# Optimization experiments

Measured on AMD Instinct MI355X. Metric: run time of the kernel, lower is better.

The kernel has to match this reference:

```python
import math
import jax
import jax.numpy as jnp
from jax import lax

D_MODEL = 2048
BATCH = 4
SEQ = 2048
DEPTH = 4
DEC_BATCH = 32
DEC_SEQ = 64
PAST_LEN = 2048

CHUNK = 64
N_MIXERS = 3
N_LAYERS_A = (DEPTH + 2) // 3
N_LAYERS_B = (DEPTH + 1) // 3
N_LAYERS_C = DEPTH // 3
DEEPNORM_ALPHA = (2.0 * DEPTH) ** 0.25
DEEPNORM_BETA = (8.0 * DEPTH) ** -0.25
LN_EPS = 1e-5
RMS_EPS = 1e-6
NEG_INF = -1e30

SSM_GROUP = 16
SSM_GROUPS = D_MODEL // SSM_GROUP
SSM_STATE = 64
SSM_DT_MIN = 1e-3
SSM_DT_MAX = 1e-1

N_HEADS_B = 16
HEAD_DIM_B = D_MODEL // N_HEADS_B
LEFT_CHUNKS = 8
BAND_CHUNKS = LEFT_CHUNKS + 1
BAND_ROWS_MAX = LEFT_CHUNKS * CHUNK
MAX_REL_DIST = 128

N_HEADS_C = 16
HGRN_KDIM = D_MODEL // N_HEADS_C
HGRN_VDIM = D_MODEL // N_HEADS_C
HGRN_BLOCK = 16

D_FF = 4 * D_MODEL

BAND_ROWS = min(BAND_ROWS_MAX, PAST_LEN)


def layer_norm(x, g, b):
    xf = x.astype(jnp.float32)
    mu = jnp.mean(xf, axis=-1, keepdims=True)
    var = jnp.mean(jnp.square(xf - mu), axis=-1, keepdims=True)
    y = (xf - mu) * lax.rsqrt(var + LN_EPS) * g.astype(jnp.float32) + b.astype(jnp.float32)
    return y.astype(x.dtype)


def sq_relu_mlp(x, w1, w2):
    return jnp.square(jax.nn.relu(x @ w1)) @ w2


def _linear_combine(e1, e2):
    a1, h1 = e1
    a2, h2 = e2
    return a1 * a2, a2 * h1 + h2


def s5_mixer(x, h0_re, h0_im, a_re, a_im, log_dt, b_re, b_im, c_re, c_im, d_skip, w_out, w_gate):
    n, t, _ = x.shape
    f32 = jnp.float32
    u = x.astype(f32).reshape(n, t, SSM_GROUPS, SSM_GROUP)
    lam = lax.complex(a_re.astype(f32), a_im.astype(f32))
    dt = jnp.exp(log_dt.astype(f32))[:, None]
    a_bar = jnp.exp(lam * dt)
    b_bar = ((a_bar - 1.0) / lam)[..., None] * lax.complex(b_re.astype(f32), b_im.astype(f32))
    c = lax.complex(c_re.astype(f32), c_im.astype(f32))
    bu = jnp.einsum('gpq,ntgq->ntgp', b_bar, u.astype(jnp.complex64))
    a_seq = jnp.broadcast_to(a_bar, (1, t) + a_bar.shape)
    a_cum, h = lax.associative_scan(_linear_combine, (a_seq, bu), axis=1)
    if h0_re is not None:
        h0 = lax.complex(h0_re.astype(f32), h0_im.astype(f32))
        h = h + a_cum * h0[:, None]
    y = jnp.real(jnp.einsum('gqp,ntgp->ntgq', c, h)) + d_skip.astype(f32).reshape(SSM_GROUPS, SSM_GROUP) * u
    y = jax.nn.gelu(y.reshape(n, t, D_MODEL)).astype(x.dtype)
    out = (y @ w_out) * jax.nn.sigmoid(y @ w_gate)
    h_last = h[:, -1]
    return out.astype(x.dtype), jnp.real(h_last), jnp.imag(h_last)


def _rel_bias(table, qpos, kpos):
    rel = jnp.clip(qpos[:, None] - kpos[None, :], -MAX_REL_DIST, MAX_REL_DIST) + MAX_REL_DIST
    return table.astype(jnp.float32)[:, rel]


def _qkv_heads(x, w_qkv):
    n, t, _ = x.shape
    q, k, v = jnp.split(x @ w_qkv, 3, axis=-1)
    shp = (n, t, N_HEADS_B, HEAD_DIM_B)
    return q.reshape(shp), k.reshape(shp), v.reshape(shp)


def chunk_attn_prompt(x, w_qkv, rel_table, w_o):
    n, t, _ = x.shape
    nc = t // CHUNK
    q, k, v = _qkv_heads(x, w_qkv)
    cshape = (n, nc, CHUNK, N_HEADS_B, HEAD_DIM_B)
    pad = jnp.zeros((n, LEFT_CHUNKS, CHUNK, N_HEADS_B, HEAD_DIM_B), k.dtype)
    kp = jnp.concatenate([pad, k.reshape(cshape)], axis=1)
    vp = jnp.concatenate([pad, v.reshape(cshape)], axis=1)
    band = jnp.arange(nc)[:, None] + jnp.arange(BAND_CHUNKS)[None, :]
    kb = kp[:, band].reshape(n, nc, BAND_CHUNKS * CHUNK, N_HEADS_B, HEAD_DIM_B)
    vb = vp[:, band].reshape(n, nc, BAND_CHUNKS * CHUNK, N_HEADS_B, HEAD_DIM_B)
    valid = jnp.repeat(band >= LEFT_CHUNKS, CHUNK, axis=1)
    bias = _rel_bias(rel_table, jnp.arange(CHUNK), jnp.arange(BAND_CHUNKS * CHUNK) - LEFT_CHUNKS * CHUNK)
    s = jnp.einsum('ncqhd,nckhd->nchqk', q.reshape(cshape), kb, preferred_element_type=jnp.float32)
    s = s * (HEAD_DIM_B ** -0.5) + bias[None, None]
    s = jnp.where(valid[None, :, None, None, :], s, NEG_INF)
    p = jax.nn.softmax(s, axis=-1).astype(v.dtype)
    o = jnp.einsum('nchqk,nckhd->ncqhd', p, vb)
    y = o.reshape(n, t, D_MODEL) @ w_o
    rows = min(BAND_ROWS_MAX, t)
    return y, k[:, t - rows:], v[:, t - rows:]


def chunk_attn_sample(x, k_cache, v_cache, w_qkv, rel_table, w_o):
    n, t, _ = x.shape
    rows = k_cache.shape[1]
    q, k, v = _qkv_heads(x, w_qkv)
    kk = jnp.concatenate([k_cache.astype(k.dtype), k], axis=1)
    vv = jnp.concatenate([v_cache.astype(v.dtype), v], axis=1)
    kpos = jnp.concatenate([jnp.arange(rows) - rows, jnp.arange(t)])
    bias = _rel_bias(rel_table, jnp.arange(t), kpos)
    s = jnp.einsum('nqhd,nkhd->nhqk', q, kk, preferred_element_type=jnp.float32) * (HEAD_DIM_B ** -0.5) + bias[None]
    p = jax.nn.softmax(s, axis=-1).astype(v.dtype)
    o = jnp.einsum('nhqk,nkhd->nqhd', p, vv)
    return o.reshape(n, t, D_MODEL) @ w_o, k, v


def hgrn2_mixer(x, s0, w_in, lb, norm_g, w_o):
    n, t, _ = x.shape
    f32 = jnp.float32
    q, f_logit, i_val, g = jnp.split(x @ w_in, 4, axis=-1)
    lbf = lb.astype(f32)
    f = lbf + (1.0 - lbf) * jax.nn.sigmoid(f_logit.astype(f32))
    log_f = jnp.log(f)
    k = 1.0 - f
    pad = (-t) % HGRN_BLOCK
    tp = t + pad
    nb = tp // HGRN_BLOCK

    def blocks(a):
        a = jnp.pad(a.astype(f32), ((0, 0), (0, pad), (0, 0)))
        return a.reshape(n, nb, HGRN_BLOCK, N_HEADS_C, -1).transpose(1, 0, 2, 3, 4)

    qb, kb, vb, lfb = blocks(q), blocks(k), blocks(i_val), blocks(log_f)
    if s0 is None:
        s0 = jnp.zeros((n, N_HEADS_C, HGRN_KDIM, HGRN_VDIM), f32)
    else:
        s0 = s0.astype(f32)
    tril = jnp.tril(jnp.ones((HGRN_BLOCK, HGRN_BLOCK), dtype=bool))
    mid = HGRN_BLOCK // 2

    def step(s, blk):
        qc, kc, vc, lfc = blk
        bcum = jnp.cumsum(lfc, axis=1)
        ref = bcum[:, mid - 1:mid]
        intra = jnp.einsum('nthk,nshk->nhts', qc * jnp.exp(bcum - ref), kc * jnp.exp(ref - bcum))
        intra = jnp.where(tril, intra, 0.0)
        o = jnp.einsum('nhts,nshv->nthv', intra, vc) + jnp.einsum('nthk,nhkv->nthv', qc * jnp.exp(bcum), s)
        blast = bcum[:, -1:]
        s_new = s * jnp.exp(blast[:, 0])[..., None] + jnp.einsum('nshk,nshv->nhkv', kc * jnp.exp(blast - bcum), vc)
        return s_new, o

    s_fin, o = lax.scan(step, s0, (qb, kb, vb, lfb))
    o = o.transpose(1, 0, 2, 3, 4).reshape(n, tp, N_HEADS_C, HGRN_VDIM)[:, :t]
    o = o * lax.rsqrt(jnp.mean(jnp.square(o), axis=-1, keepdims=True) + RMS_EPS) * norm_g.astype(f32)
    o = (o.reshape(n, t, D_MODEL) * jax.nn.silu(g.astype(f32))).astype(x.dtype)
    return o @ w_o, s_fin


def setup_inputs(seed: int = 0) -> dict:
    key = jax.random.key(seed)
    keys = jax.random.split(key, 32)
    counter = iter(range(32))
    f32 = jnp.float32

    def nrm(shape, scale):
        return scale * jax.random.normal(keys[next(counter)], shape, f32)

    d_inv = D_MODEL ** -0.5
    x_prompt = nrm((BATCH, SEQ, D_MODEL), 1.0)
    x_sample = nrm((DEC_BATCH, DEC_SEQ, D_MODEL), 1.0)
    state_ssm_re = nrm((N_LAYERS_A, DEC_BATCH, SSM_GROUPS, SSM_STATE), 0.1)
    state_ssm_im = nrm((N_LAYERS_A, DEC_BATCH, SSM_GROUPS, SSM_STATE), 0.1)
    cache_attn_k = nrm((N_LAYERS_B, DEC_BATCH, BAND_ROWS, N_HEADS_B, HEAD_DIM_B), 1.0)
    cache_attn_v = nrm((N_LAYERS_B, DEC_BATCH, BAND_ROWS, N_HEADS_B, HEAD_DIM_B), 1.0)
    state_hgrn = nrm((N_LAYERS_C, DEC_BATCH, N_HEADS_C, HGRN_KDIM, HGRN_VDIM), 0.5)

    n_idx = jnp.arange(SSM_STATE, dtype=f32)
    ssm_a_re = -0.5 + nrm((N_LAYERS_A, SSM_GROUPS, SSM_STATE), 0.01)
    ssm_a_im = math.pi * n_idx + nrm((N_LAYERS_A, SSM_GROUPS, SSM_STATE), 0.01)
    ssm_log_dt = jax.random.uniform(keys[next(counter)], (N_LAYERS_A, SSM_GROUPS), f32,
                                    math.log(SSM_DT_MIN), math.log(SSM_DT_MAX))
    ssm_b_re = nrm((N_LAYERS_A, SSM_GROUPS, SSM_STATE, SSM_GROUP), SSM_GROUP ** -0.5)
    ssm_b_im = nrm((N_LAYERS_A, SSM_GROUPS, SSM_STATE, SSM_GROUP), SSM_GROUP ** -0.5)
    ssm_c_re = nrm((N_LAYERS_A, SSM_GROUPS, SSM_GROUP, SSM_STATE), 0.5)
    ssm_c_im = nrm((N_LAYERS_A, SSM_GROUPS, SSM_GROUP, SSM_STATE), 0.5)
    ssm_d = nrm((N_LAYERS_A, D_MODEL), 1.0)
    ssm_w_out = nrm((N_LAYERS_A, D_MODEL, D_MODEL), d_inv * DEEPNORM_BETA)
    ssm_w_gate = nrm((N_LAYERS_A, D_MODEL, D_MODEL), d_inv)

    qkv_scale = jnp.concatenate([jnp.ones((2 * D_MODEL,), f32), jnp.full((D_MODEL,), DEEPNORM_BETA, f32)])
    attn_w_qkv = nrm((N_LAYERS_B, D_MODEL, 3 * D_MODEL), d_inv) * qkv_scale
    attn_rel_bias = nrm((N_LAYERS_B, N_HEADS_B, 2 * MAX_REL_DIST + 1), 0.1)
    attn_w_o = nrm((N_LAYERS_B, D_MODEL, D_MODEL), d_inv * DEEPNORM_BETA)

    in_scale = jnp.concatenate([jnp.ones((2 * D_MODEL,), f32), jnp.full((D_MODEL,), DEEPNORM_BETA, f32),
                                jnp.ones((D_MODEL,), f32)])
    hgrn_w_in = nrm((N_LAYERS_C, D_MODEL, 4 * D_MODEL), d_inv) * in_scale
    hgrn_lb_logits = nrm((DEPTH, D_MODEL), 0.1)
    hgrn_norm_g = 1.0 + nrm((N_LAYERS_C, HGRN_VDIM), 0.01)
    hgrn_w_o = nrm((N_LAYERS_C, D_MODEL, D_MODEL), d_inv * DEEPNORM_BETA)

    ln_mix_g = 1.0 + nrm((DEPTH, D_MODEL), 0.01)
    ln_mix_b = nrm((DEPTH, D_MODEL), 0.01)
    ln_ffn_g = 1.0 + nrm((DEPTH, D_MODEL), 0.01)
    ln_ffn_b = nrm((DEPTH, D_MODEL), 0.01)
    ffn_w1 = nrm((DEPTH, D_MODEL, D_FF), d_inv * DEEPNORM_BETA)
    ffn_w2 = nrm((DEPTH, D_FF, D_MODEL), D_FF ** -0.5 * DEEPNORM_BETA)

    return {
        'x_prompt': x_prompt, 'x_sample': x_sample,
        'state_ssm_re': state_ssm_re, 'state_ssm_im': state_ssm_im,
        'cache_attn_k': cache_attn_k, 'cache_attn_v': cache_attn_v,
        'state_hgrn': state_hgrn,
        'ssm_a_re': ssm_a_re, 'ssm_a_im': ssm_a_im, 'ssm_log_dt': ssm_log_dt,
        'ssm_b_re': ssm_b_re, 'ssm_b_im': ssm_b_im, 'ssm_c_re': ssm_c_re, 'ssm_c_im': ssm_c_im,
# ... rest of the reference not shown
```

## Files before the change

kernel.hip:

```cpp
#include <hip/hip_runtime.h>
#include <cstdio>
#include <cstdint>

#define LAS __attribute__((address_space(3)))
typedef unsigned short bf16_t;
typedef short bf16x8 __attribute__((ext_vector_type(8)));
typedef float f32x4 __attribute__((ext_vector_type(4)));
typedef float f32x2 __attribute__((ext_vector_type(2)));
typedef unsigned u32x4 __attribute__((ext_vector_type(4)));
typedef unsigned u32x2 __attribute__((ext_vector_type(2)));

constexpr int D = 2048, SEQ = 2048, NB = 4, DB = 32, DSEQ = 64, FF = 8192;
constexpr int MP = NB * SEQ, MS = DB * DSEQ, M = MP + MS;
constexpr int NG = 128, NP = 64, NQ = 16;
constexpr int NH = 16, HD = 128;
constexpr float ALPHA = 1.6817928305074290f;
constexpr float LN_EPS = 1e-5f, RMS_EPS = 1e-6f;
constexpr size_t O_YP = 0, O_YS = O_YP + (size_t)MP * D, O_SRP = O_YS + (size_t)MS * D, O_SIP = O_SRP + 2 * NB * NG * NP,
                 O_KP = O_SIP + 2 * NB * NG * NP, O_VP = O_KP + (size_t)NB * 512 * D, O_HP = O_VP + (size_t)NB * 512 * D,
                 O_SRS = O_HP + (size_t)NB * NH * 128 * 128, O_SIS = O_SRS + 2 * DB * NG * NP, O_KS = O_SIS + 2 * DB * NG * NP,
                 O_VS = O_KS + (size_t)MS * D, O_HS = O_VS + (size_t)MS * D, O_END = O_HS + (size_t)DB * NH * 128 * 128;

constexpr size_t MiB = 1u << 20;
constexpr size_t WS_CTL = 0;
constexpr size_t WS_WSSM = 1 * MiB;
constexpr size_t WS_WQKV = WS_WSSM + 32 * MiB;
constexpr size_t WS_WAO = WS_WQKV + 24 * MiB;
constexpr size_t WS_WHIN = WS_WAO + 8 * MiB;
constexpr size_t WS_WHO = WS_WHIN + 32 * MiB;
constexpr size_t WS_WF1 = WS_WHO + 8 * MiB;
constexpr size_t WS_WF2 = WS_WF1 + 128 * MiB;
constexpr size_t WS_X = WS_WF2 + 128 * MiB;
constexpr size_t WS_XB = WS_X + 80 * MiB;
constexpr size_t WS_Z = WS_XB + 40 * MiB;
constexpr size_t WS_H = WS_Z + 80 * MiB;
constexpr size_t WS_Y = WS_H + 160 * MiB;
constexpr size_t WS_PAR = WS_Y + 40 * MiB;
constexpr size_t WS_SCR = WS_PAR + 8 * MiB;
constexpr size_t WS_END = WS_SCR + 252 * MiB;
constexpr size_t SCR_PART = 200 * MiB;
constexpr size_t PAR_ABAR = 0;
constexpr size_t PAR_BBAR = PAR_ABAR + 2 * NG * NP * 2 * 4;
constexpr size_t PAR_LB = PAR_BBAR + (size_t)2 * NG * NP * NQ * 2 * 4;
constexpr size_t PAR_BFRAG = PAR_LB + D * 4;
constexpr size_t PAR_CFRAG = PAR_BFRAG + (size_t)2 * NG * 8 * 64 * 16;
constexpr size_t PAR_END = PAR_CFRAG + (size_t)2 * NG * 4 * 64 * 16;
static_assert(PAR_END <= 8 * MiB, "params region");

__device__ __forceinline__ unsigned f2bf(float f) { unsigned u = __builtin_bit_cast(unsigned, f); return (u + 0x7fffu + ((u >> 16) & 1u)) >> 16; }
typedef __bf16 bf16x2_t __attribute__((ext_vector_type(2)));
__device__ __forceinline__ unsigned pk2(float lo, float hi) { const f32x2 v = {lo, hi}; return __builtin_bit_cast(unsigned, __builtin_convertvector(v, bf16x2_t)); }
typedef _Float16 f16x2_t __attribute__((ext_vector_type(2)));
__device__ __forceinline__ unsigned pkh2(float lo, float hi) { const f32x2 v = {lo, hi}; return __builtin_bit_cast(unsigned, __builtin_convertvector(v, f16x2_t)); }
__device__ __forceinline__ f32x2 uph2(unsigned w) { return __builtin_convertvector(__builtin_bit_cast(f16x2_t, w), f32x2); }
__device__ __forceinline__ float bf2f(bf16_t b) { return __builtin_bit_cast(float, (unsigned)b << 16); }
__device__ __forceinline__ float sigmoidf_(float x) { return __builtin_amdgcn_rcpf(1.0f + __expf(-x)); }
__device__ __forceinline__ float gelu_tanh(float x) { const float t = 1.5957691216057308f * (x + 0.044715f * x * x * x); return x * __builtin_amdgcn_rcpf(1.0f + __expf(-t)); }

__device__ __forceinline__ int tid_fresh() { int t = threadIdx.x; asm volatile("" : "+v"(t)); return t; }
namespace pg8 {
constexpr int BM = 256, BK = 64, HALF = 128, HTB = HALF * BK * 2, STAGE_BYTES = 8 * HTB, NXCD = 8, WGM = 8;
__host__ __device__ __forceinline__ int lds_byte(int r, int c) { const int st = (r >> 4) * 2 + (c >> 5), rr = r & 15, cc = c & 31, ob = rr * 64 + cc * 2; return st * 1024 + (ob ^ (((ob >> 9) & 1) << 5)); }
__host__ __device__ __forceinline__ void stage_rc(int b, int& R, int& C) { const int st = b / 1024, sb = b % 1024, swz = sb ^ (((sb >> 9) & 1) << 5); R = (st >> 1) * 16 + swz / 64; C = (st & 1) * 32 + (swz % 64) / 2; }
__host__ __device__ __forceinline__ int perm32(int rho) { const int n = rho >> 4, i = rho & 15; return 8 * (i >> 2) + 4 * n + (i & 3); }

struct Unit { int pm, pn, k0, nt, part; };
struct Gemm { const bf16_t* A; const bf16_t* Bt; int lda, ldb; };

struct StaticOrder {
    int nM, nN, nwg, G, c, nt;
    __host__ __device__ void init(int M_, int N_, int K_, int G_, int c_) { nM = M_ / BM; nN = N_ / BM; nwg = nM * nN; G = G_; c = c_; nt = K_ / BK; }
    __host__ __device__ bool next(int i, Unit& u) const {
        const long L = (long)i * G + c; if (L >= nwg) return false;
        int wgid = (int)L; { const int q = nwg / NXCD, r = nwg % NXCD, xcd = wgid % NXCD, off = wgid / NXCD; wgid = (xcd < r ? xcd * (q + 1) : r * (q + 1) + (xcd - r) * q) + off; }
        const int nig = WGM * nN, gid = wgid / nig, fm = gid * WGM, gsz = (nM - fm) < WGM ? (nM - fm) : WGM;
        u.pm = fm + ((wgid % nig) % gsz); u.pn = (wgid % nig) / gsz; u.k0 = 0; u.nt = nt; u.part = 0; return true;
    }
    __device__ __forceinline__ void a_ready(const Unit&) const {}
    __device__ __forceinline__ void done(const Unit&) const {}
};

struct BStatOrder {
    int x, j, tpx, nM, nt;
    __host__ __device__ void init(int M_, int N_, int K_, int c_) { x = c_ & 7; j = c_ >> 3; tpx = N_ / BM / 8; nM = M_ / BM; nt = K_ / BK; }
    __host__ __device__ bool next(int r, Unit& u) const {
        const int q = r * 32 + j; if (q >= nM * tpx) return false;
        u.pm = q / tpx; u.pn = x * tpx + (q - u.pm * tpx); u.k0 = 0; u.nt = nt; u.part = 0; return true;
    }
    __device__ __forceinline__ void a_ready(const Unit&) const {}
    __device__ __forceinline__ void done(const Unit&) const {}
};
struct SplitOrder {
    int x, i, ntf;
    __host__ __device__ void init(int K_, int c_) { x = c_ & 7; i = c_ >> 3; ntf = K_ / BK; }
    __host__ __device__ bool next(int r, Unit& u) const {
        const int gidx = 4 * x + (i >> 3);
        if (r == 0) { u.pm = gidx; u.pn = i & 7; u.k0 = 0; u.nt = ntf; u.part = 0; return true; }
        if (r == 1) { const int part = gidx & 3; u.pm = 32 + (gidx >> 2); u.pn = i & 7; u.nt = ntf >> 2; u.k0 = part * (ntf >> 2) * BK; u.part = part; return true; }
        return false;
    }
    __device__ __forceinline__ void a_ready(const Unit&) const {}
    __device__ __forceinline__ void done(const Unit&) const {}
};
__device__ __forceinline__ unsigned cvt_pk_bf16(float lo, float hi) { return pk2(lo, hi); }

template <class Epi, class Sched, bool ABLK = false, bool ALIGN_EPI = true, bool SP2 = true>
__device__ __forceinline__ void gemm_phase(LAS unsigned char* lds, const Gemm g, const Sched& S, const Epi& E) {
    const int tid = tid_fresh(), wid = __builtin_amdgcn_readfirstlane(tid >> 6), lane = tid & 63, wr = wid >> 2, wc = wid & 3, fr = lane & 15, fq = lane >> 4;
    unsigned voffA[2], voffB[2];
#pragma unroll
    for (int i = 0; i < 2; ++i) { int R, C; stage_rc(tid * 16 + i * 8192, R, C); const int r32 = Epi::PERM ? perm32(R & 31) : (R & 31);
        const int Rb = Epi::ADJ ? 64 * (R >> 5) + r32 : (R & ~31) + r32;
        voffA[i] = (unsigned)(R * (ABLK ? 64 : g.lda) + C) * 2u; voffB[i] = (unsigned)(Rb * g.ldb + C) * 2u; }
    const size_t kstep = (size_t)(BK * 2);
    const size_t hstepA = (size_t)HALF * (ABLK ? 64 : g.lda) * 2, hstepB = (size_t)(Epi::ADJ ? 32 : HALF) * g.ldb * 2;
    const size_t tstepB = (size_t)BM * g.ldb * 2;
    const unsigned ldsw = (unsigned)wid * 1024u;
    const int aoff = lds_byte(wr * 64 + fr, fq * 8), boff = lds_byte(wc * 32 + fr, fq * 8);
#define PG8_SA(b, h) (((b) * 2 + (h)) * HTB)
#define PG8_SB(b, h) ((4 + (b) * 2 + (h)) * HTB)
#define PG8_STAGE(bufoff, gbase, voff) do { _Pragma("unroll") for (int _i = 0; _i < 2; ++_i) \
        __builtin_amdgcn_global_load_lds((const unsigned*)((const char*)(gbase) + (voff)[_i]), (LAS unsigned*)(lds + (bufoff) + ldsw + _i * 8192), 16, 0, 0); } while (0)
#define PG8_LDA(dst, b, h) do { _Pragma("unroll") for (int m = 0; m < 4; ++m) _Pragma("unroll") for (int k = 0; k < 2; ++k) dst[m][k] = *(const LAS bf16x8*)(lds + PG8_SA(b, h) + aoff + m * 2048 + k * 1024); } while (0)
#define PG8_LDB(dst, b, h) do { _Pragma("unroll") for (int n = 0; n < 2; ++n) _Pragma("unroll") for (int k = 0; k < 2; ++k) dst[n][k] = *(const LAS bf16x8*)(lds + PG8_SB(b, h) + boff + n * 2048 + k * 1024); } while (0)
#define PG8_MMA(ai, bj, At, Bt) do { __builtin_amdgcn_s_setprio(1); _Pragma("unroll") for (int m = 0; m < 4; ++m) _Pragma("unroll") for (int n = 0; n < 2; ++n) _Pragma("unroll") for (int k = 0; k < 2; ++k) \
        acc[ai][bj][m][n] = __builtin_amdgcn_mfma_f32_16x16x32_bf16(Bt[n][k], At[m][k], acc[ai][bj][m][n], 0, 0, 0); __builtin_amdgcn_s_setprio(0); } while (0)
#define PG8_WAIT_V(n) asm volatile("s_waitcnt vmcnt(" #n ")" ::: "memory")
#define PG8_WAIT_L(n) asm volatile("s_waitcnt lgkmcnt(" #n ")" ::: "memory")
#define PG8_BAR __builtin_amdgcn_s_barrier()
#define PG8_SCHED __builtin_amdgcn_sched_barrier(0)
    Unit cur, nxt; int ui = 0;
    if (!S.next(0, cur)) return;
    f32x4 acc[2][2][4][2];
#pragma unroll
    for (int a = 0; a < 2; ++a)
#pragma unroll
        for (int b = 0; b < 2; ++b)
#pragma unroll
            for (int m = 0; m < 4; ++m)
#pragma unroll
                for (int n = 0; n < 2; ++n) acc[a][b][m][n] = (f32x4){0.f, 0.f, 0.f, 0.f};
    bf16x8 At[4][2], B0[2][2], B1[2][2];
    auto a_unit = [&](const Unit& u) -> const char* { return ABLK ? (const char*)g.A + (size_t)u.pm * ((size_t)g.lda / 64) * 32768 : (const char*)g.A + (size_t)u.pm * 2 * hstepA; };
    auto a_tile = [&](const char* ub, int tau) -> const char* { return ub + (size_t)tau * (ABLK ? (size_t)32768 : kstep); };
    const char* uA = a_unit(cur); int tbA = cur.k0 / BK;
    const char* cA = a_tile(uA, tbA); const char* cB = (const char*)g.Bt + (size_t)cur.pn * tstepB + (size_t)cur.k0 * 2;
    S.a_ready(cur);
    if constexpr (SP2) {
        PG8_STAGE(PG8_SB(0, 0), cB, voffB); PG8_STAGE(PG8_SB(0, 1), cB + hstepB, voffB); PG8_STAGE(PG8_SA(0, 0), cA, voffA); PG8_STAGE(PG8_SA(0, 1), cA + hstepA, voffA);
        if (wr == 1) PG8_BAR;
        PG8_WAIT_V(2); PG8_BAR;
        PG8_STAGE(PG8_SB(1, 0), cB + kstep, voffB); PG8_STAGE(PG8_SA(1, 0), a_tile(uA, tbA + 1), voffA); PG8_STAGE(PG8_SB(1, 1), cB + hstepB + kstep, voffB);
        PG8_WAIT_V(6); PG8_BAR;
    } else {
        PG8_STAGE(PG8_SB(0, 0), cB, voffB); PG8_STAGE(PG8_SA(0, 0), cA, voffA); PG8_STAGE(PG8_SB(0, 1), cB + hstepB, voffB); PG8_STAGE(PG8_SA(0, 1), cA + hstepA, voffA);
        if (wr == 1) PG8_BAR;
        PG8_WAIT_V(4); PG8_BAR;
        PG8_STAGE(PG8_SB(1, 0), cB + kstep, voffB); PG8_STAGE(PG8_SA(1, 0), a_tile(uA, tbA + 1), voffA); PG8_STAGE(PG8_SB(1, 1), cB + hstepB + kstep, voffB);
        PG8_WAIT_V(6); PG8_BAR;
    }
    for (;;) {
        const bool has_next = S.next(ui + 1, nxt);
        const int nt = cur.nt;
        const char* nuA = has_next ? a_unit(nxt) : uA; const int ntbA = has_next ? nxt.k0 / BK : tbA; const char* nB = has_next ? (const char*)g.Bt + (size_t)nxt.pn * tstepB + (size_t)nxt.k0 * 2 : cB;
        for (int t = 0; t < nt; t += 2) {
            const bool last = (t == nt - 2);
            const char* a1 = a_tile(uA, tbA + t + 1);
            const char* a2 = last ? a_tile(nuA, ntbA) : a_tile(uA, tbA + t + 2); const char* b2 = last ? nB : cB + (size_t)(t + 2) * kstep;
            const char* a3 = last ? a_tile(nuA, ntbA + 1) : a_tile(uA, tbA + t + 3); const char* b3 = b2 + kstep;
            if (last && has_next) S.a_ready(nxt);
            if constexpr (SP2) {
            PG8_LDB(B0, 0, 0); PG8_LDB(B1, 0, 1); PG8_SCHED; PG8_LDA(At, 0, 0); PG8_STAGE(PG8_SA(1, 1), a1 + hstepA, voffA);
            PG8_WAIT_V(8); PG8_WAIT_L(0); PG8_BAR; PG8_MMA(0, 0, At, B0); PG8_MMA(0, 1, At, B1); PG8_BAR; PG8_SCHED;
            PG8_LDA(At, 0, 1); PG8_STAGE(PG8_SB(0, 0), b2, voffB); PG8_STAGE(PG8_SB(0, 1), b2 + hstepB, voffB); PG8_STAGE(PG8_SA(0, 0), a2, voffA);
            PG8_WAIT_V(8); PG8_WAIT_L(0); PG8_BAR; PG8_MMA(1, 0, At, B0); PG8_MMA(1, 1, At, B1); PG8_BAR; PG8_SCHED;
            PG8_LDB(B0, 1, 0); PG8_LDB(B1, 1, 1); PG8_SCHED; PG8_LDA(At, 1, 0); PG8_STAGE(PG8_SA(0, 1), a2 + hstepA, voffA);
            PG8_WAIT_V(8); PG8_WAIT_L(0); PG8_BAR; PG8_MMA(0, 0, At, B0); PG8_MMA(0, 1, At, B1); PG8_BAR; PG8_SCHED;
            PG8_LDA(At, 1, 1); PG8_STAGE(PG8_SB(1, 0), b3, voffB); PG8_STAGE(PG8_SB(1, 1), b3 + hstepB, voffB); PG8_STAGE(PG8_SA(1, 0), a3, voffA);
            PG8_WAIT_V(8); PG8_WAIT_L(0); PG8_BAR; PG8_MMA(1, 0, At, B0); PG8_MMA(1, 1, At, B1); PG8_BAR; PG8_SCHED;
            } else {
            PG8_LDB(B0, 0, 0); PG8_SCHED; PG8_LDA(At, 0, 0); PG8_STAGE(PG8_SA(1, 1), a1 + hstepA, voffA);
            PG8_WAIT_L(8); PG8_BAR; PG8_WAIT_L(0); PG8_MMA(0, 0, At, B0); PG8_BAR; PG8_SCHED;
            PG8_LDB(B1, 0, 1); PG8_STAGE(PG8_SB(0, 0), b2, voffB);
            PG8_BAR; PG8_WAIT_L(0); PG8_MMA(0, 1, At, B1); PG8_BAR;
            PG8_LDA(At, 0, 1); PG8_STAGE(PG8_SA(0, 0), a2, voffA);
            PG8_BAR; PG8_WAIT_L(0); PG8_MMA(1, 0, At, B0); PG8_BAR; PG8_SCHED;
            PG8_STAGE(PG8_SB(0, 1), b2 + hstepB, voffB);
            PG8_WAIT_V(6); PG8_BAR; PG8_MMA(1, 1, At, B1); PG8_BAR;
            PG8_LDB(B0, 1, 0); PG8_SCHED; PG8_LDA(At, 1, 0); PG8_STAGE(PG8_SA(0, 1), a2 + hstepA, voffA);
            PG8_WAIT_L(8); PG8_BAR; PG8_WAIT_L(0); PG8_MMA(0, 0, At, B0); PG8_BAR; PG8_SCHED;
            PG8_LDB(B1, 1, 1); PG8_STAGE(PG8_SB(1, 0), b3, voffB);
            PG8_BAR; PG8_WAIT_L(0); PG8_MMA(0, 1, At, B1); PG8_BAR;
            PG8_LDA(At, 1, 1); PG8_STAGE(PG8_SA(1, 0), a3, voffA);
            PG8_BAR; PG8_WAIT_L(0); PG8_MMA(1, 0, At, B0); PG8_BAR; PG8_SCHED;
            PG8_STAGE(PG8_SB(1, 1), b3 + hstepB, voffB);
            PG8_WAIT_V(6); PG8_BAR; PG8_MMA(1, 1, At, B1); PG8_BAR;
            }
        }
        if constexpr (ALIGN_EPI) { if (wr == 0) PG8_BAR; }
        E(acc, cur, wr, wc, fr, fq); S.done(cur);
        if (!has_next) break;
#pragma unroll
        for (int a = 0; a < 2; ++a)
#pragma unroll
            for (int b = 0; b < 2; ++b)
#pragma unroll
                for (int m = 0; m < 4; ++m)
#pragma unroll
                    for (int n = 0; n < 2; ++n) acc[a][b][m][n] = (f32x4){0.f, 0.f, 0.f, 0.f};
        cur = nxt; uA = nuA; tbA = ntbA; cB = nB; ++ui;
        if constexpr (ALIGN_EPI) { if (wr == 1) PG8_BAR; }
    }
    PG8_WAIT_V(0);
    if constexpr (!ALIGN_EPI) { if (wr == 0) PG8_BAR; }
    PG8_BAR;
#undef PG8_SA
#undef PG8_SB
#undef PG8_STAGE
#undef PG8_LDA
#undef PG8_LDB
#undef PG8_MMA
#undef PG8_WAIT_V
#undef PG8_WAIT_L
#undef PG8_BAR
#undef PG8_SCHED
}
}

using pg8::Unit;
struct ResSrc { const float* xp; const float* xs; const bf16_t* xb;
    __device__ __forceinline__ f32x4 ld4(int r, int col) const {
        if (xb) { const u32x2 w = *(const u32x2*)(xb + (size_t)r * D + col);
            return (f32x4){__builtin_bit_cast(float, w.x << 16), __builtin_bit_cast(float, w.x & 0xffff0000u), __builtin_bit_cast(float, w.y << 16), __builtin_bit_cast(float, w.y & 0xffff0000u)}; }
        return *(const f32x4*)((r < MP ? xp + (size_t)r * D : xs + (size_t)(r - MP) * D) + col); } };

__device__ __forceinline__ u32x4 ror8(u32x4 v) { u32x4 r;
#pragma unroll
    for (int i = 0; i < 4; ++i) r[i] = (unsigned)__builtin_amdgcn_mov_dpp((int)v[i], 0x128, 0xf, 0xf, true);
    return r; }
__device__ __forceinline__ void store_pair(unsigned char* own, size_t stride8, int hi_off, u32x4 lo, u32x4 hi, bool upper) {
    const u32x4 tlo = ror8(lo), thi = ror8(hi);
    const u32x4 A = upper ? thi : lo, B = upper ? hi : tlo;
    unsigned char* pa = upper ? own - stride8 + hi_off : own;
    unsigned char* pb = upper ? own + hi_off : own + stride8;
    *(u32x4*)pa = A; *(u32x4*)pb = B;
}
__device__ __forceinline__ void store_pair_f(float* own, size_t stride8_elems, f32x4 lo, f32x4 hi, bool upper) {
    store_pair((unsigned char*)own, stride8_elems * 4, 64, __builtin_bit_cast(u32x4, lo), __builtin_bit_cast(u32x4, hi), upper);
}
struct EpiSsmGate {
    static constexpr bool PERM = true, ADJ = false;
    bf16_t* Z;
// ... 88 lines not shown
        } else {
            bf16_t* base = QIG + (size_t)(t == 0 ? 0 : t - 1) * M * D;
#pragma unroll
            for (int ai = 0; ai < 2; ++ai)
#pragma unroll
                for (int m = 0; m < 4; ++m) { u32x4 w[2];
#pragma unroll
                    for (int bj = 0; bj < 2; ++bj) { const f32x4 v0 = acc[ai][bj][m][0], v1 = acc[ai][bj][m][1]; w[bj].x = pk2(v0[0], v0[1]); w[bj].y = pk2(v0[2], v0[3]); w[bj].z = pk2(v1[0], v1[1]); w[bj].w = pk2(v1[2], v1[3]); }
                    store_pair((unsigned char*)(base + (size_t)(row0 + ai * 128 + m * 16) * D + col0), (size_t)8 * D * 2, 64, w[0], w[1], fr >= 8); }
        }
    }
};

struct Args { const float* in[30]; float* out; unsigned char* ws; };


__device__ __forceinline__ float wave_sum(float v) {
#pragma unroll
    for (int o = 1; o < 64; o <<= 1) v += __shfl_xor(v, o);
    return v;
}

#define XB_TMO      128
#define XB_XCNT(j)  (256  + 64 * (j))
#define XB_XSUB(j)  (1280 + 64 * (j))
#define XB_XGEN(j)  (2304 + 64 * (j))
#define XB_TOP      3328
#define XB_TOPGEN   3392
#define XCD_BAR_WORDS 3456
#define XB_SPIN_CAP (1u << 18)
__device__ __forceinline__ unsigned xb_ld(unsigned* p)              { return __hip_atomic_load(p, __ATOMIC_RELAXED, __HIP_MEMORY_SCOPE_AGENT); }
__device__ __forceinline__ unsigned xb_add(unsigned* p, unsigned v) { return __hip_atomic_fetch_add(p, v, __ATOMIC_RELAXED, __HIP_MEMORY_SCOPE_AGENT); }
__device__ __forceinline__ unsigned xb_xcc_id() { return (unsigned)__builtin_amdgcn_s_getreg((3 << 11) | 20) & 0xFu; }
#define XB_SPIN(cond, bar) do { unsigned _sp = 0; while (cond) { __builtin_amdgcn_s_sleep(1); \
    if ((++_sp & 255u) == 0u) { if (xb_ld(&(bar)[XB_TMO])) break; if (_sp > XB_SPIN_CAP) { atomicAdd(&(bar)[XB_TMO], 1u); break; } } } } while (0)
struct XcdBarrier { unsigned* bar; unsigned x; volatile LAS unsigned* st; };
__device__ __forceinline__ XcdBarrier xcd_barrier_post(unsigned* bar, volatile LAS unsigned* st) {
    XcdBarrier b; b.bar = bar; b.x = xb_xcc_id(); b.st = st;
    if (threadIdx.x == 0) (void)xb_add(&bar[XB_XCNT(b.x)], 1u);
    return b;
}
__device__ __forceinline__ void xcd_barrier_complete(unsigned* bar, unsigned x, unsigned& nloc, unsigned& nx) {
    const unsigned G = gridDim.x * gridDim.y * gridDim.z;
    unsigned sum, cnt, mine, sp = 0u;
    for (;;) {
        sum = 0u; cnt = 0u; mine = 0u;
#pragma unroll
        for (unsigned j = 0; j < 16; ++j) { const unsigned c = xb_ld(&bar[XB_XCNT(j)]); sum += c; cnt += (c > 0u) ? 1u : 0u; mine = (j == x) ? c : mine; }
        if (sum == G) break;
        __builtin_amdgcn_s_sleep(1);
        if ((++sp & 255u) == 0u) { if (xb_ld(&bar[XB_TMO])) break; if (sp > XB_SPIN_CAP) { atomicAdd(&bar[XB_TMO], 1u); break; } }
    }
    nloc = mine > 0u ? mine : 1u; nx = cnt > 0u ? cnt : 1u;
}
__device__ __forceinline__ void xcd_barrier(const XcdBarrier& b) {
    asm volatile("s_waitcnt vmcnt(0)" ::: "memory");
    __syncthreads();
    if (threadIdx.x == 0) {
        unsigned* bar = b.bar;
        __builtin_amdgcn_s_waitcnt(0);
        unsigned nloc = b.st[0], nx = b.st[1];
        if (nloc == 0u) { xcd_barrier_complete(bar, b.x, nloc, nx); b.st[0] = nloc; b.st[1] = nx; }
        const unsigned old = xb_add(&bar[XB_XSUB(b.x)], 1u);
        const unsigned gen = old / nloc;
        if (old + 1u == (gen + 1u) * nloc) {
            __builtin_amdgcn_fence(__ATOMIC_RELEASE, "agent");
            asm volatile("s_waitcnt vmcnt(0)" ::: "memory");
            const unsigned og = xb_add(&bar[XB_TOP], 1u);
            const unsigned tg = og / nx;
            if (og + 1u == (tg + 1u) * nx) xb_add(&bar[XB_TOPGEN], 1u);
            else XB_SPIN(xb_ld(&bar[XB_TOPGEN]) == tg, bar);
            __builtin_amdgcn_fence(__ATOMIC_ACQUIRE, "agent");
            xb_add(&bar[XB_XGEN(b.x)], 1u);
            asm volatile("s_waitcnt vmcnt(0)" ::: "memory");
        } else {
            XB_SPIN(xb_ld(&bar[XB_XGEN(b.x)]) == gen, bar);
            __builtin_amdgcn_fence(__ATOMIC_ACQUIRE, "agent");
            asm volatile("s_waitcnt vmcnt(0)" ::: "memory");
        }
    }
    __syncthreads();
}

struct ConvItem { const float* src; bf16_t* dst; int N, K; };
constexpr int CONV_ITEMS = (4 * 2048 + 6144 + 2048 + 8192 + 2048 + 8 * 8192) / 2;
constexpr int CONV_LDS = 64 * 65 * 4;
__device__ __forceinline__ ConvItem conv_decode(const Args& a, int it) {
    unsigned char* ws = a.ws; const float* W; bf16_t* WT; int K, N, mode = 0;
    if (it < 4 * 1024) { const int m = it >> 10; it &= 1023; const int jj = m >> 1; mode = 1 + (m & 1); W = a.in[15 + (m & 1)] + (size_t)jj * D * D; WT = (bf16_t*)(ws + WS_WSSM) + (size_t)jj * 4096 * D; K = D; N = D; }
    else if ((it -= 4 * 1024) < 3072) { W = a.in[17]; WT = (bf16_t*)(ws + WS_WQKV); K = D; N = 3 * D; }
    else if ((it -= 3072) < 1024) { W = a.in[19]; WT = (bf16_t*)(ws + WS_WAO); K = D; N = D; }
    else if ((it -= 1024) < 4096) { W = a.in[20]; WT = (bf16_t*)(ws + WS_WHIN); K = D; N = 4 * D; }
    else if ((it -= 4096) < 1024) { W = a.in[23]; WT = (bf16_t*)(ws + WS_WHO); K = D; N = D; }
    else if ((it -= 1024) < 4 * 4096) { const int l = it >> 12; it &= 4095; W = a.in[28] + (size_t)l * D * FF; WT = (bf16_t*)(ws + WS_WF1) + (size_t)l * FF * D; K = D; N = FF; }
    else { it -= 4 * 4096; const int l = it >> 12; it &= 4095; W = a.in[29] + (size_t)l * FF * D; WT = (bf16_t*)(ws + WS_WF2) + (size_t)l * D * FF; K = FF; N = D; }
    const int nb = N / 64, kb = it / nb, n0 = 64 * (it - kb * nb), k0 = 64 * kb;
    const int row0 = mode == 0 ? n0 : 256 * (n0 >> 7) + 128 * (mode - 1) + (n0 & 127);
    ConvItem c; c.src = W + (size_t)k0 * N + n0; c.dst = WT + (size_t)row0 * K + k0; c.N = N; c.K = K; return c;
}
__device__ __forceinline__ void conv_load(const ConvItem& c, f32x4 (&wv)[16], int lane) {
#pragma unroll
    for (int i = 0; i < 16; ++i) wv[i] = __builtin_nontemporal_load((const f32x4*)(c.src + (size_t)(4 * i + (lane >> 4)) * c.N + 4 * (lane & 15)));
}
__device__ __forceinline__ void conv_store(const ConvItem& c, const f32x4 (&wv)[16], LAS float* scr, int lane) {
#pragma unroll
    for (int i = 0; i < 16; ++i) { LAS float* d = scr + (4 * i + (lane >> 4)) * 65 + 4 * (lane & 15); d[0] = wv[i][0]; d[1] = wv[i][1]; d[2] = wv[i][2]; d[3] = wv[i][3]; }
    asm volatile("s_waitcnt lgkmcnt(0)" ::: "memory");
    const int cc = lane & 7;
#pragma unroll
    for (int j = 0; j < 8; ++j) { const int n = (lane >> 3) + 8 * j; const LAS float* sp = scr + (8 * cc) * 65 + n;
        u32x4 o; o.x = pk2(sp[0 * 65], sp[1 * 65]); o.y = pk2(sp[2 * 65], sp[3 * 65]); o.z = pk2(sp[4 * 65], sp[5 * 65]); o.w = pk2(sp[6 * 65], sp[7 * 65]);
        *(u32x4*)(c.dst + (size_t)n * c.K + 8 * cc) = o; }
    asm volatile("s_waitcnt lgkmcnt(0)" ::: "memory");
}
__device__ __forceinline__ void conv_worker(const Args& a, LAS float* scr, int w, int nw, int lane) {
    f32x4 va[16], vb[16];
    int it = w; if (it >= CONV_ITEMS) return;
    ConvItem ca = conv_decode(a, it), cb = ca; conv_load(ca, va, lane);
    for (;;) {
        const bool hb = it + nw < CONV_ITEMS; if (hb) { cb = conv_decode(a, it + nw); conv_load(cb, vb, lane); }
        conv_store(ca, va, scr, lane); if (!hb) break; it += nw;
        const bool ha = it + nw < CONV_ITEMS; if (ha) { ca = conv_decode(a, it + nw); conv_load(ca, va, lane); }
        conv_store(cb, vb, scr, lane); if (!ha) break; it += nw;
    }
}
__device__ __forceinline__ void params1_item(const Args& a, int idx) {
    unsigned char* par = a.ws + WS_PAR;
    if (idx < 2 * NG * NP) {
        const int j = idx / (NG * NP), g = (idx / NP) % NG;
        const double are = a.in[7][idx], aim = a.in[8][idx], dt = exp((double)a.in[9][j * NG + g]);
        const double e = exp(are * dt), cr = e * cos(aim * dt), ci = e * sin(aim * dt);
        float* ab = (float*)(par + PAR_ABAR) + (size_t)idx * 2; ab[0] = (float)cr; ab[1] = (float)ci;
    }
    if (idx < D) {
        const float* lg = a.in[21]; float v0 = lg[idx], v1 = lg[D + idx], v2 = lg[2 * D + idx], v3 = lg[3 * D + idx];
        const float mx = fmaxf(fmaxf(v0, v1), fmaxf(v2, v3));
        v0 = expf(v0 - mx); v1 = expf(v1 - mx); v2 = expf(v2 - mx); v3 = expf(v3 - mx);
        ((float*)(par + PAR_LB))[idx] = (v1 + v2) / (v0 + v1 + v2 + v3);
    }
}
__device__ __forceinline__ void params2_item(const Args& a, int idx);
__device__ __forceinline__ void ph_params(const Args& a, int nblk, int b) {
    const int tid = tid_fresh(); const int nth = nblk * 512;
    for (int idx = b * 512 + tid; idx < 2 * NG * 8 * 64 + 2 * NG * 4 * 64; idx += nth) params2_item(a, idx);
    for (int idx = b * 512 + tid; idx < 2 * NG * NP; idx += nth) params1_item(a, idx);
}

template <int C> __device__ __forceinline__ float dppf(float v) { return __builtin_bit_cast(float, __builtin_amdgcn_mov_dpp(__builtin_bit_cast(int, v), C, 0xf, 0xf, true)); }
__device__ __forceinline__ float wave_sum_dpp(float v) {
    v += dppf<0x121>(v); v += dppf<0x122>(v); v += dppf<0x124>(v); v += dppf<0x128>(v);
    const int iv = __builtin_bit_cast(int, v);
    return (__builtin_bit_cast(float, __builtin_amdgcn_readlane(iv, 0)) + __builtin_bit_cast(float, __builtin_amdgcn_readlane(iv, 16))) + (__builtin_bit_cast(float, __builtin_amdgcn_readlane(iv, 32)) + __builtin_bit_cast(float, __builtin_amdgcn_readlane(iv, 48)));
}
__device__ __forceinline__ void ph_ln(const Args& a, int L, int which, bool final_, bool split, bool wr_x, bool res_inputs, int nblk, int b) {
    unsigned char* ws = a.ws; const bf16_t* P = (const bf16_t*)(ws + WS_SCR + SCR_PART);
    const bf16_t* Z = (const bf16_t*)(ws + WS_Z); float* Xo = final_ ? a.out : (float*)(ws + WS_X); bf16_t* XB = (bf16_t*)(ws + WS_XB);
    auto lo = [](unsigned w) -> float { return __builtin_bit_cast(float, w << 16); }; auto hi = [](unsigned w) -> float { return __builtin_bit_cast(float, w & 0xffff0000u); };
    const float* gam = a.in[which ? 26 : 24] + (size_t)L * D; const float* bet = a.in[which ? 27 : 25] + (size_t)L * D;
    const int tid = tid_fresh(); const int lane = tid & 63, gw = b * 8 + (tid >> 6), ngw = nblk * 8;
    f32x4 gg[4][2], bb[4][2];
#pragma unroll
    for (int j = 0; j < 4; ++j)
#pragma unroll
        for (int h = 0; h < 2; ++h) { gg[j][h] = *(const f32x4*)(gam + 512 * j + 8 * lane + 4 * h); bb[j][h] = *(const f32x4*)(bet + 512 * j + 8 * lane + 4 * h); }
    u32x4 zc[4], xc[4];
    auto ldrow = [&](int r) { const u32x4* zr = (const u32x4*)(Z + (size_t)r * D) + lane;
#pragma unroll
        for (int j = 0; j < 4; ++j) zc[j] = zr[64 * j];
        if (!res_inputs) { const u32x4* xr = (const u32x4*)(XB + (size_t)r * D) + lane;
#pragma unroll
            for (int j = 0; j < 4; ++j) xc[j] = xr[64 * j]; } };
    if (gw < M) ldrow(gw);
    for (int r = gw; r < M; r += ngw) {
        float v[4][8];
#pragma unroll
        for (int j = 0; j < 4; ++j)
#pragma unroll
            for (int e = 0; e < 4; ++e) { v[j][2 * e] = lo(zc[j][e]); v[j][2 * e + 1] = hi(zc[j][e]); }
        if (!res_inputs) {
#pragma unroll
            for (int j = 0; j < 4; ++j)
#pragma unroll
                for (int e = 0; e < 4; ++e) { v[j][2 * e] += ALPHA * lo(xc[j][e]); v[j][2 * e + 1] += ALPHA * hi(xc[j][e]); } }
        if (r + ngw < M) ldrow(r + ngw);
        if (split && r >= MP) {
#pragma unroll
            for (int p = 0; p < 3; ++p) { const u32x4* pr = (const u32x4*)(P + ((size_t)p * MS + (r - MP)) * D) + lane;
#pragma unroll
                for (int j = 0; j < 4; ++j) { const u32x4 w = pr[64 * j];
#pragma unroll
                    for (int e = 0; e < 4; ++e) { v[j][2 * e] += lo(w[e]); v[j][2 * e + 1] += hi(w[e]); } } } }
        if (res_inputs) { const f32x4* xr = (const f32x4*)(r < MP ? a.in[0] + (size_t)r * D : a.in[1] + (size_t)(r - MP) * D) + 2 * lane;
#pragma unroll
            for (int j = 0; j < 4; ++j)
#pragma unroll
// ... 705 lines not shown
```

Baseline: 4.204 ms.

## Store converted B weights in pre-tiled blocked layout for contiguous GEMM staging

The fp32-to-bf16 weight conversion now writes each transposed weight into 256-row by 64-column blocks, with the row permutation the GEMM staging expects already applied. The GEMM gains a BBLK mode, on by default, that addresses B tiles as contiguous 32KB blocks instead of strided rows. This is meant to make the B-operand global-to-LDS loads contiguous and cut address and TLB overhead. It couples the conversion layout tightly to the GEMM tiling and permutation logic, so any mismatch gives wrong results.

```diff
diff --git a/kernel.hip b/kernel.hip
--- a/kernel.hip
+++ b/kernel.hip
@@ -104,17 +104,19 @@
 };
 __device__ __forceinline__ unsigned cvt_pk_bf16(float lo, float hi) { return pk2(lo, hi); }
 
-template <class Epi, class Sched, bool ABLK = false, bool ALIGN_EPI = true, bool SP2 = true>
+template <class Epi, class Sched, bool ABLK = false, bool ALIGN_EPI = true, bool SP2 = true, bool BBLK = true>
 __device__ __forceinline__ void gemm_phase(LAS unsigned char* lds, const Gemm g, const Sched& S, const Epi& E) {
     const int tid = tid_fresh(), wid = __builtin_amdgcn_readfirstlane(tid >> 6), lane = tid & 63, wr = wid >> 2, wc = wid & 3, fr = lane & 15, fq = lane >> 4;
     unsigned voffA[2], voffB[2];
 #pragma unroll
     for (int i = 0; i < 2; ++i) { int R, C; stage_rc(tid * 16 + i * 8192, R, C); const int r32 = Epi::PERM ? perm32(R & 31) : (R & 31);
         const int Rb = Epi::ADJ ? 64 * (R >> 5) + r32 : (R & ~31) + r32;
-        voffA[i] = (unsigned)(R * (ABLK ? 64 : g.lda) + C) * 2u; voffB[i] = (unsigned)(Rb * g.ldb + C) * 2u; }
+        voffA[i] = (unsigned)(R * (ABLK ? 64 : g.lda) + C) * 2u; voffB[i] = BBLK ? (unsigned)(R * 64 + C) * 2u : (unsigned)(Rb * g.ldb + C) * 2u; }
     const size_t kstep = (size_t)(BK * 2);
-    const size_t hstepA = (size_t)HALF * (ABLK ? 64 : g.lda) * 2, hstepB = (size_t)(Epi::ADJ ? 32 : HALF) * g.ldb * 2;
-    const size_t tstepB = (size_t)BM * g.ldb * 2;
+    const size_t hstepA = (size_t)HALF * (ABLK ? 64 : g.lda) * 2, hstepB = BBLK ? (size_t)16384 : (size_t)(Epi::ADJ ? 32 : HALF) * g.ldb * 2;
+    const size_t tstepB = BBLK ? ((size_t)g.ldb / 64) * 32768 : (size_t)BM * g.ldb * 2;
+    const size_t kstepB = BBLK ? (size_t)32768 : kstep;
+    auto b_k0 = [&](int k0) -> size_t { return BBLK ? (size_t)(k0 / BK) * 32768 : (size_t)k0 * 2; };
     const unsigned ldsw = (unsigned)wid * 1024u;
     const int aoff = lds_byte(wr * 64 + fr, fq * 8), boff = lds_byte(wc * 32 + fr, fq * 8);
 #define PG8_SA(b, h) (((b) * 2 + (h)) * HTB)
@@ -144,30 +146,30 @@
     auto a_unit = [&](const Unit& u) -> const char* { return ABLK ? (const char*)g.A + (size_t)u.pm * ((size_t)g.lda / 64) * 32768 : (const char*)g.A + (size_t)u.pm * 2 * hstepA; };
     auto a_tile = [&](const char* ub, int tau) -> const char* { return ub + (size_t)tau * (ABLK ? (size_t)32768 : kstep); };
     const char* uA = a_unit(cur); int tbA = cur.k0 / BK;
-    const char* cA = a_tile(uA, tbA); const char* cB = (const char*)g.Bt + (size_t)cur.pn * tstepB + (size_t)cur.k0 * 2;
+    const char* cA = a_tile(uA, tbA); const char* cB = (const char*)g.Bt + (size_t)cur.pn * tstepB + b_k0(cur.k0);
     S.a_ready(cur);
     if constexpr (SP2) {
         PG8_STAGE(PG8_SB(0, 0), cB, voffB); PG8_STAGE(PG8_SB(0, 1), cB + hstepB, voffB); PG8_STAGE(PG8_SA(0, 0), cA, voffA); PG8_STAGE(PG8_SA(0, 1), cA + hstepA, voffA);
         if (wr == 1) PG8_BAR;
         PG8_WAIT_V(2); PG8_BAR;
-        PG8_STAGE(PG8_SB(1, 0), cB + kstep, voffB); PG8_STAGE(PG8_SA(1, 0), a_tile(uA, tbA + 1), voffA); PG8_STAGE(PG8_SB(1, 1), cB + hstepB + kstep, voffB);
+        PG8_STAGE(PG8_SB(1, 0), cB + kstepB, voffB); PG8_STAGE(PG8_SA(1, 0), a_tile(uA, tbA + 1), voffA); PG8_STAGE(PG8_SB(1, 1), cB + hstepB + kstepB, voffB);
         PG8_WAIT_V(6); PG8_BAR;
     } else {
         PG8_STAGE(PG8_SB(0, 0), cB, voffB); PG8_STAGE(PG8_SA(0, 0), cA, voffA); PG8_STAGE(PG8_SB(0, 1), cB + hstepB, voffB); PG8_STAGE(PG8_SA(0, 1), cA + hstepA, voffA);
         if (wr == 1) PG8_BAR;
         PG8_WAIT_V(4); PG8_BAR;
-        PG8_STAGE(PG8_SB(1, 0), cB + kstep, voffB); PG8_STAGE(PG8_SA(1, 0), a_tile(uA, tbA + 1), voffA); PG8_STAGE(PG8_SB(1, 1), cB + hstepB + kstep, voffB);
+        PG8_STAGE(PG8_SB(1, 0), cB + kstepB, voffB); PG8_STAGE(PG8_SA(1, 0), a_tile(uA, tbA + 1), voffA); PG8_STAGE(PG8_SB(1, 1), cB + hstepB + kstepB, voffB);
         PG8_WAIT_V(6); PG8_BAR;
     }
     for (;;) {
         const bool has_next = S.next(ui + 1, nxt);
         const int nt = cur.nt;
-        const char* nuA = has_next ? a_unit(nxt) : uA; const int ntbA = has_next ? nxt.k0 / BK : tbA; const char* nB = has_next ? (const char*)g.Bt + (size_t)nxt.pn * tstepB + (size_t)nxt.k0 * 2 : cB;
+        const char* nuA = has_next ? a_unit(nxt) : uA; const int ntbA = has_next ? nxt.k0 / BK : tbA; const char* nB = has_next ? (const char*)g.Bt + (size_t)nxt.pn * tstepB + b_k0(nxt.k0) : cB;
         for (int t = 0; t < nt; t += 2) {
             const bool last = (t == nt - 2);
             const char* a1 = a_tile(uA, tbA + t + 1);
-            const char* a2 = last ? a_tile(nuA, ntbA) : a_tile(uA, tbA + t + 2); const char* b2 = last ? nB : cB + (size_t)(t + 2) * kstep;
-            const char* a3 = last ? a_tile(nuA, ntbA + 1) : a_tile(uA, tbA + t + 3); const char* b3 = b2 + kstep;
+            const char* a2 = last ? a_tile(nuA, ntbA) : a_tile(uA, tbA + t + 2); const char* b2 = last ? nB : cB + (size_t)(t + 2) * kstepB;
+            const char* a3 = last ? a_tile(nuA, ntbA + 1) : a_tile(uA, tbA + t + 3); const char* b3 = b2 + kstepB;
             if (last && has_next) S.a_ready(nxt);
             if constexpr (SP2) {
             PG8_LDB(B0, 0, 0); PG8_LDB(B1, 0, 1); PG8_SCHED; PG8_LDA(At, 0, 0); PG8_STAGE(PG8_SA(1, 1), a1 + hstepA, voffA);
@@ -422,7 +424,12 @@
     __syncthreads();
 }
 
-struct ConvItem { const float* src; bf16_t* dst; int N, K; };
+struct ConvItem { const float* src; bf16_t* dst; int N, K, w0, adj; };
+__host__ __device__ __forceinline__ int invperm32(int v) { return 16 * ((v >> 2) & 1) + 4 * (v >> 3) + (v & 3); }
+__device__ __forceinline__ int conv_rowoff(int w, int adj) {
+    const int h = adj ? (w >> 5) & 1 : w >> 7, R = adj ? 32 * (w >> 6) + invperm32(w & 31) : 32 * ((w & 127) >> 5) + invperm32(w & 31);
+    return (h * 128 + R) * 64;
+}
 constexpr int CONV_ITEMS = (4 * 2048 + 6144 + 2048 + 8192 + 2048 + 8 * 8192) / 2;
 constexpr int CONV_LDS = 64 * 65 * 4;
 __device__ __forceinline__ ConvItem conv_decode(const Args& a, int it) {
@@ -436,7 +443,7 @@
     else { it -= 4 * 4096; const int l = it >> 12; it &= 4095; W = a.in[29] + (size_t)l * FF * D; WT = (bf16_t*)(ws + WS_WF2) + (size_t)l * D * FF; K = FF; N = D; }
     const int nb = N / 64, kb = it / nb, n0 = 64 * (it - kb * nb), k0 = 64 * kb;
     const int row0 = mode == 0 ? n0 : 256 * (n0 >> 7) + 128 * (mode - 1) + (n0 & 127);
-    ConvItem c; c.src = W + (size_t)k0 * N + n0; c.dst = WT + (size_t)row0 * K + k0; c.N = N; c.K = K; return c;
+    ConvItem c; c.src = W + (size_t)k0 * N + n0; c.dst = WT + ((size_t)(row0 >> 8) * (K / 64) + kb) * 16384; c.N = N; c.K = K; c.w0 = row0 & 255; c.adj = mode == 0; return c;
 }
 __device__ __forceinline__ void conv_load(const ConvItem& c, f32x4 (&wv)[16], int lane) {
 #pragma unroll
@@ -450,7 +457,7 @@
 #pragma unroll
     for (int j = 0; j < 8; ++j) { const int n = (lane >> 3) + 8 * j; const LAS float* sp = scr + (8 * cc) * 65 + n;
         u32x4 o; o.x = pk2(sp[0 * 65], sp[1 * 65]); o.y = pk2(sp[2 * 65], sp[3 * 65]); o.z = pk2(sp[4 * 65], sp[5 * 65]); o.w = pk2(sp[6 * 65], sp[7 * 65]);
-        *(u32x4*)(c.dst + (size_t)n * c.K + 8 * cc) = o; }
+        *(u32x4*)(c.dst + conv_rowoff(c.w0 + n, c.adj) + 8 * cc) = o; }
     asm volatile("s_waitcnt lgkmcnt(0)" ::: "memory");
 }
 __device__ __forceinline__ void conv_worker(const Args& a, LAS float* scr, int w, int nw, int lane) {
```

New measurement: 4.128 ms (median of 2 runs). About the same (-1.8%).
